# Kernel optimization log

Hardware: AMD Instinct MI355X
Metric: run time of the kernel (lower is better)

The kernel has to match this reference:

```python
"""Hybrid conditioned decoder trunk: DEPTH layers of (parallel-head-group token mixing + PEER channel mixing).

Inputs:
  x               (BATCH, SEQ, D_MODEL)  residual stream
  c               (BATCH, D_MODEL)       per-sequence conditioning vector
  rel_bias        (N_BUCKETS, N_Q_HEADS) T5 relative-position bias table, shared by all layers
  per-layer parameters stacked on a leading DEPTH axis (see setup_inputs)
Output:
  (BATCH, SEQ, D_MODEL)

Each layer:
  h   = RMSNorm(x) * (1 + scale1) + shift1                       (adaLN from c)
  P   = h @ W_in, columns split into head groups of three mixers:
        A: short gated conv      y = B * conv3(C * h_c)
        B: sliding-window GQA (window 128) + QK-norm + T5 bias + per-head sinks
        C: chunked spatial gating y = u * (tril(W_s) LN(v) + b) inside 128-position chunks
  x   = x + gate1 * (concat_g RMSNorm_g(y_g) @ W_out)
  h2  = RMSNorm(x) * (1 + scale2) + shift2
  x   = x + gate2 * PEER(h2)   (product-key retrieval over 128^2 single-neuron experts)
"""
import math
import jax, jax.numpy as jnp
from jax import lax
import numpy as np

D_MODEL = 1024
BATCH = 8
SEQ = 4096
DEPTH = 4

D_MIX = D_MODEL
HEAD_DIM = 64
N_Q_HEADS = 8
N_KV_HEADS = 2
GQA_GROUP = N_Q_HEADS // N_KV_HEADS
D_ATTN = N_Q_HEADS * HEAD_DIM
D_KV = N_KV_HEADS * HEAD_DIM
WINDOW = 128
ATT_BLOCK = 128
N_BUCKETS = 32
MAX_DISTANCE = 128
D_CONV = D_MIX // 4
CONV_WIDTH = 3
D_SGU = D_MIX // 4
SGU_GROUPS = 4
SGU_GROUP_DIM = D_SGU // SGU_GROUPS
SGU_CHUNK = 128
IN_SPLITS = (D_ATTN, D_KV, D_KV, D_CONV, D_CONV, D_CONV, D_SGU, D_SGU)
D_IN = D_ATTN + 2 * D_KV + 3 * D_CONV + 2 * D_SGU
PEER_HEADS = 8
PEER_TOPK = 16
N_KEYS = 128
N_EXPERTS = N_KEYS * N_KEYS
PEER_QDIM = 256
PEER_HALF = PEER_QDIM // 2
PEER_TOKEN_BLOCK = 128
EPS = 1e-6
NEG_INF = -1e30


def rms_norm(x, g):
    xf = x.astype(jnp.float32)
    y = xf * lax.rsqrt(jnp.mean(xf * xf, axis=-1, keepdims=True) + EPS)
    return (y * g.astype(jnp.float32)).astype(x.dtype)


def t5_causal_bucket(dist):
    max_exact = N_BUCKETS // 2
    d = jnp.maximum(dist, 0)
    log_ratio = jnp.log(jnp.maximum(d, 1).astype(jnp.float32) / max_exact) / math.log(MAX_DISTANCE / max_exact)
    large = max_exact + (log_ratio * (N_BUCKETS - max_exact)).astype(jnp.int32)
    large = jnp.minimum(large, N_BUCKETS - 1)
    return jnp.where(d < max_exact, d, large)


def sliding_window_attention(q, k, v, sink, rel_bias):
    B, S = q.shape[0], q.shape[1]
    nb = S // ATT_BLOCK
    qb = q.reshape(B, nb, ATT_BLOCK, N_KV_HEADS, GQA_GROUP, HEAD_DIM)
    kb = k.reshape(B, nb, ATT_BLOCK, N_KV_HEADS, HEAD_DIM)
    vb = v.reshape(B, nb, ATT_BLOCK, N_KV_HEADS, HEAD_DIM)

    def with_prev(t):
        prev = jnp.pad(t[:, :-1], ((0, 0), (1, 0), (0, 0), (0, 0), (0, 0)))
        return jnp.concatenate([prev, t], axis=2)

    kw, vw = with_prev(kb), with_prev(vb)
    logits = jnp.einsum('bnqkgd,bnskd->bnkgqs', qb, kw,
                        preferred_element_type=jnp.float32) * (HEAD_DIM ** -0.5)
    q_idx = jnp.arange(ATT_BLOCK)[:, None]
    s_idx = jnp.arange(2 * ATT_BLOCK)[None, :]
    dist = q_idx + ATT_BLOCK - s_idx
    in_window = (dist >= 0) & (dist < WINDOW)
    blk = jnp.arange(nb)[:, None, None]
    key_exists = (blk * ATT_BLOCK + s_idx[None] - ATT_BLOCK) >= 0
    mask = in_window[None] & key_exists
    bias = rel_bias.astype(jnp.float32)[t5_causal_bucket(dist)]
    bias = bias.transpose(2, 0, 1).reshape(N_KV_HEADS, GQA_GROUP, ATT_BLOCK, 2 * ATT_BLOCK)
    logits = jnp.where(mask[None, :, None, None], logits + bias, NEG_INF)
    sink_l = sink.astype(jnp.float32).reshape(1, 1, N_KV_HEADS, GQA_GROUP, 1, 1)
    m = jnp.maximum(jnp.max(logits, axis=-1, keepdims=True), sink_l)
    p = jnp.exp(logits - m)
    p = p / (jnp.sum(p, axis=-1, keepdims=True) + jnp.exp(sink_l - m))
    out = jnp.einsum('bnkgqs,bnskd->bnqkgd', p.astype(v.dtype), vw)
    return out.reshape(B, S, D_ATTN)


def short_conv_mixer(b_gate, c_gate, h, conv_w):
    S = h.shape[1]
    z = c_gate * h
    zp = jnp.pad(z, ((0, 0), (CONV_WIDTH - 1, 0), (0, 0)))
    conv = zp[:, 0:S] * conv_w[0]
    for j in range(1, CONV_WIDTH):
        conv = conv + zp[:, j:j + S] * conv_w[j]
    return b_gate * conv


def chunked_spatial_gating(u, v, w_s, b_s):
    B, S = u.shape[0], u.shape[1]
    nc = S // SGU_CHUNK
    vf = v.astype(jnp.float32).reshape(B, S, SGU_GROUPS, SGU_GROUP_DIM)
    mu = jnp.mean(vf, axis=-1, keepdims=True)
    var = jnp.mean(jnp.square(vf - mu), axis=-1, keepdims=True)
    vn = ((vf - mu) * lax.rsqrt(var + EPS)).astype(v.dtype)
    vn = vn.reshape(B, nc, SGU_CHUNK, SGU_GROUPS, SGU_GROUP_DIM)
    causal = jnp.tril(jnp.ones((SGU_CHUNK, SGU_CHUNK), dtype=w_s.dtype))
    w = w_s * causal[None]
    mixed = jnp.einsum('gts,bnsgc->bntgc', w, vn) + b_s.T[None, None, :, :, None]
    return u * mixed.reshape(B, S, D_SGU)


def peer_ffn(h, w_pq, sub_keys, expert_down, expert_up):
    B, S, D = h.shape
    tokens = h.reshape(-1, PEER_TOKEN_BLOCK, D)

    def block(t):
        T = t.shape[0]
        q = (t @ w_pq).reshape(T, PEER_HEADS, 2, PEER_HALF)
        s = jnp.einsum('thpk,hpnk->thpn', q, sub_keys, preferred_element_type=jnp.float32)
        top_s, top_i = lax.top_k(s, PEER_TOPK)
        cand_s = top_s[:, :, 0, :, None] + top_s[:, :, 1, None, :]
        cand_i = top_i[:, :, 0, :, None] * N_KEYS + top_i[:, :, 1, None, :]
        best_s, best_pos = lax.top_k(cand_s.reshape(T, PEER_HEADS, PEER_TOPK * PEER_TOPK), PEER_TOPK)
        experts = jnp.take_along_axis(cand_i.reshape(T, PEER_HEADS, PEER_TOPK * PEER_TOPK), best_pos, axis=-1)
        gate = jax.nn.softmax(best_s, axis=-1)
        u = expert_down[experts]
        act = jax.nn.gelu(jnp.einsum('td,thkd->thk', t, u, preferred_element_type=jnp.float32),
                          approximate=False)
        wgt = (gate * act).astype(t.dtype)
        vv = expert_up[experts]
        return jnp.einsum('thk,thkd->td', wgt, vv)

    return lax.map(block, tokens).reshape(B, S, D)


def hybrid_layer(x, c_act, rel_bias, w_ada, b_ada, norm1_g, norm2_g, w_in, q_norm_g, k_norm_g,
                 attn_sink, conv_w, sgu_w, sgu_b, out_norm_g, w_out, peer_wq, peer_sub_keys,
                 peer_down, peer_up):
    B, S = x.shape[0], x.shape[1]
    mod = (c_act @ w_ada + b_ada)[:, None, :]
    sh1, sc1, g1, sh2, sc2, g2 = jnp.split(mod, 6, axis=-1)
    h = rms_norm(x, norm1_g) * (1 + sc1) + sh1
    proj = h @ w_in
    split_pts = [int(i) for i in np.cumsum(IN_SPLITS)[:-1]]
    q, k, v, cb, cc, ch, su, sv = jnp.split(proj, split_pts, axis=-1)
    q = rms_norm(q.reshape(B, S, N_Q_HEADS, HEAD_DIM), q_norm_g)
    k = rms_norm(k.reshape(B, S, N_KV_HEADS, HEAD_DIM), k_norm_g)
    v = v.reshape(B, S, N_KV_HEADS, HEAD_DIM)
    y_attn = sliding_window_attention(q, k, v, attn_sink, rel_bias)
    y_conv = short_conv_mixer(cb, cc, ch, conv_w)
    y_sgu = chunked_spatial_gating(su, sv, sgu_w, sgu_b)
    ga, gc, gs = jnp.split(out_norm_g, [D_ATTN, D_ATTN + D_CONV])
    merged = jnp.concatenate([rms_norm(y_attn, ga), rms_norm(y_conv, gc), rms_norm(y_sgu, gs)], axis=-1)
    x = x + g1 * (merged @ w_out)
    h2 = rms_norm(x, norm2_g) * (1 + sc2) + sh2
    x = x + g2 * peer_ffn(h2, peer_wq, peer_sub_keys, peer_down, peer_up)
    return x


def setup_inputs(seed: int = 0) -> dict:
    key = jax.random.key(seed)
    ks = jax.random.split(key, 20)
    f32 = jnp.float32
    nrm = lambda k, shape, s: jax.random.normal(k, shape, f32) * s
    return {
        "x": nrm(ks[0], (BATCH, SEQ, D_MODEL), 1.0),
        "c": nrm(ks[1], (BATCH, D_MODEL), 1.0),
        "rel_bias": nrm(ks[2], (N_BUCKETS, N_Q_HEADS), 0.5),
        "w_ada": nrm(ks[3], (DEPTH, D_MODEL, 6 * D_MODEL), 0.5 * D_MODEL ** -0.5),
        "b_ada": nrm(ks[4], (DEPTH, 6 * D_MODEL), 0.02),
        "norm1_g": 1.0 + nrm(ks[5], (DEPTH, D_MODEL), 0.02),
        "norm2_g": 1.0 + nrm(ks[6], (DEPTH, D_MODEL), 0.02),
        "w_in": nrm(ks[7], (DEPTH, D_MODEL, D_IN), D_MODEL ** -0.5),
        "q_norm_g": 1.0 + nrm(ks[8], (DEPTH, HEAD_DIM), 0.02),
        "k_norm_g": 1.0 + nrm(ks[9], (DEPTH, HEAD_DIM), 0.02),
        "attn_sink": nrm(ks[10], (DEPTH, N_Q_HEADS), 0.5),
        "conv_w": nrm(ks[11], (DEPTH, CONV_WIDTH, D_CONV), CONV_WIDTH ** -0.5),
        "sgu_w": nrm(ks[12], (DEPTH, SGU_GROUPS, SGU_CHUNK, SGU_CHUNK), SGU_CHUNK ** -0.5),
        "sgu_b": 1.0 + nrm(ks[13], (DEPTH, SGU_GROUPS, SGU_CHUNK), 0.02),
        "out_norm_g": 1.0 + nrm(ks[14], (DEPTH, D_MIX), 0.02),
        "w_out": nrm(ks[15], (DEPTH, D_MIX, D_MODEL), D_MIX ** -0.5),
        "peer_wq": nrm(ks[16], (DEPTH, D_MODEL, PEER_HEADS * PEER_QDIM), D_MODEL ** -0.5),
        "peer_sub_keys": nrm(ks[17], (DEPTH, PEER_HEADS, 2, N_KEYS, PEER_HALF), PEER_HALF ** -0.5),
        "peer_down": nrm(ks[18], (DEPTH, N_EXPERTS, D_MODEL), D_MODEL ** -0.5),
        "peer_up": nrm(ks[19], (DEPTH, N_EXPERTS, D_MODEL), 0.5 * PEER_HEADS ** -0.5),
    }


def reference(x, c, rel_bias, w_ada, b_ada, norm1_g, norm2_g, w_in, q_norm_g, k_norm_g, attn_sink,
              conv_w, sgu_w, sgu_b, out_norm_g, w_out, peer_wq, peer_sub_keys, peer_down, peer_up):
    c_act = jax.nn.silu(c)
    for l in range(DEPTH):
        x = hybrid_layer(x, c_act, rel_bias, w_ada[l], b_ada[l], norm1_g[l], norm2_g[l], w_in[l],
                         q_norm_g[l], k_norm_g[l], attn_sink[l], conv_w[l], sgu_w[l], sgu_b[l],
                         out_norm_g[l], w_out[l], peer_wq[l], peer_sub_keys[l], peer_down[l], peer_up[l])
    return x
```

## Files before the change

### kernel.hip

```cpp
#include <hip/hip_runtime.h>
#include <cstdio>
#include <cstdint>
#include <hip/hip_cooperative_groups.h>
namespace cg = cooperative_groups;


namespace op {
#define DI __device__ __forceinline__
typedef unsigned short bf16_t;
typedef short bf16x8 __attribute__((ext_vector_type(8)));
typedef float f32x16 __attribute__((ext_vector_type(16)));
typedef float f32x2 __attribute__((ext_vector_type(2)));
typedef unsigned u32x4 __attribute__((ext_vector_type(4)));
typedef unsigned u32x2 __attribute__((ext_vector_type(2)));
typedef __bf16 bf16v2 __attribute__((ext_vector_type(2)));
constexpr int D = 1024, NB = 8, S = 4096, DEPTH = 4, T = NB * S, NTILE = T / 128;
constexpr float EPS = 1e-6f;
constexpr int PL_SEID = 0, PL_SWGT = 32768, PL_END = 98304, PL_RIDX = 98304;
constexpr int LDS_EPI = 32768, LDS_SSQ = 102400, LDS_RSTD1 = 110592, LDS_BIAS = 128 * 1024, LDS_BYTES = 132 * 1024;
constexpr int REP_GEMM = 1, REP_ROUTE = 1, REP_MIX = 1, REP_NORM = 1, REP_P0 = 1;
#define MFMA32(a, b, c) __builtin_amdgcn_mfma_f32_32x32x16_bf16((a), (b), (c), 0, 0, 0)

DI unsigned pk2(float lo, float hi) { f32x2 v = {lo, hi}; return __builtin_bit_cast(unsigned, __builtin_convertvector(v, bf16v2)); }
DI int opaque_v(int x) { asm volatile("" : "+v"(x)); return x; }
DI int opaque_s(int x) { asm volatile("" : "+s"(x)); return x; }
DI int crow(int reg, int hh) { return (reg & 3) + 8 * (reg >> 2) + 4 * hh; }
DI float wave_sum(float v) {
#pragma unroll
    for (int o = 1; o < 64; o <<= 1) v += __shfl_xor(v, o);
    return v;
}

DI int col_perm(int npos, int mode) {
    if (mode == 1 && npos >= 1024 && npos < 1536) { const int q = npos - 1024, w = q >> 6, nb = (q >> 5) & 1, r = q & 31; return (nb ? 1280 : 1024) + 32 * w + r; }
    return npos;
}
DI void conv_wfrag_item(const float* __restrict__ W, int N, int KB, bf16_t* __restrict__ WF, int gid, int mode) {
    const int l = gid & 63, kb = (gid >> 6) % KB, nbt = (gid >> 6) / KB, r = l & 31, hh = l >> 5;
    const int n = col_perm(nbt * 32 + r, mode);
    const float* p = W + (size_t)(kb * 16 + 8 * hh) * N + n;
    float v[8];
#pragma unroll
    for (int j = 0; j < 8; ++j) v[j] = p[(size_t)j * N];
    u32x4 o; o.x = pk2(v[0], v[1]); o.y = pk2(v[2], v[3]); o.z = pk2(v[4], v[5]); o.w = pk2(v[6], v[7]);
    *(u32x4*)(WF + (size_t)gid * 8) = o;
}

DI void norm_to_frag(const float* __restrict__ x, const float* __restrict__ g, const float* __restrict__ sh, const float* __restrict__ sc, bf16_t* __restrict__ hA, float* rstd_lds, int tile, int tid, bool have_rstd) {
    tid = opaque_v(tid); tile = opaque_s(tile);
    const int w = tid >> 6, lane = tid & 63;
    float cg[16], cs[16], ch[16];
#pragma unroll
    for (int j = 0; j < 2; ++j)
#pragma unroll
        for (int q = 0; q < 2; ++q) {
            const int c = 512 * j + 8 * lane + 4 * q;
            const float4 a = *(const float4*)(g + c), b = *(const float4*)(sc + c), d = *(const float4*)(sh + c);
            cg[8 * j + 4 * q] = a.x * (1.f + b.x); cg[8 * j + 4 * q + 1] = a.y * (1.f + b.y); cg[8 * j + 4 * q + 2] = a.z * (1.f + b.z); cg[8 * j + 4 * q + 3] = a.w * (1.f + b.w);
            ch[8 * j + 4 * q] = d.x; ch[8 * j + 4 * q + 1] = d.y; ch[8 * j + 4 * q + 2] = d.z; ch[8 * j + 4 * q + 3] = d.w;
            cs[8 * j + 4 * q] = 0.f; cs[8 * j + 4 * q + 1] = 0.f; cs[8 * j + 4 * q + 2] = 0.f; cs[8 * j + 4 * q + 3] = 0.f;
        }
    (void)cs;
#pragma unroll 4
    for (int rr = 0; rr < 16; ++rr) {
        const int row = w * 16 + rr;
        const float* xr = x + ((size_t)tile * 128 + row) * D + 8 * lane;
        float v[16];
#pragma unroll
        for (int j = 0; j < 2; ++j)
#pragma unroll
            for (int q = 0; q < 2; ++q) { const float4 a = *(const float4*)(xr + 512 * j + 4 * q); v[8 * j + 4 * q] = a.x; v[8 * j + 4 * q + 1] = a.y; v[8 * j + 4 * q + 2] = a.z; v[8 * j + 4 * q + 3] = a.w; }
        float r;
        if (have_rstd) r = rstd_lds[row];
        else {
            float ss = 0.f;
#pragma unroll
            for (int e = 0; e < 16; ++e) ss += v[e] * v[e];
            r = rsqrtf(wave_sum(ss) * (1.f / D) + EPS);
        }
        bf16_t* orow = hA + ((size_t)tile * 128 + row) * D + 8 * lane;
#pragma unroll
        for (int j = 0; j < 2; ++j) {
            u32x4 o;
            o.x = pk2(v[8 * j] * r * cg[8 * j] + ch[8 * j], v[8 * j + 1] * r * cg[8 * j + 1] + ch[8 * j + 1]);
            o.y = pk2(v[8 * j + 2] * r * cg[8 * j + 2] + ch[8 * j + 2], v[8 * j + 3] * r * cg[8 * j + 3] + ch[8 * j + 3]);
            o.z = pk2(v[8 * j + 4] * r * cg[8 * j + 4] + ch[8 * j + 4], v[8 * j + 5] * r * cg[8 * j + 5] + ch[8 * j + 5]);
            o.w = pk2(v[8 * j + 6] * r * cg[8 * j + 6] + ch[8 * j + 6], v[8 * j + 7] * r * cg[8 * j + 7] + ch[8 * j + 7]);
            *(u32x4*)(orow + 512 * j) = o;
        }
    }
}

template <int ORIENT>
DI void kloop(f32x16 (&acc)[4][2], const bf16_t* __restrict__ At, const bf16_t* __restrict__ W0, const bf16_t* __restrict__ W1, char* lds, int tid, int lane) {
    tid = opaque_v(tid); lane = opaque_v(lane);
#pragma unroll
    for (int mb = 0; mb < 4; ++mb)
#pragma unroll
        for (int nb = 0; nb < 2; ++nb)
#pragma unroll
            for (int i = 0; i < 16; ++i) acc[mb][nb][i] = 0.f;
    {
    const int c8_ = (tid >> 3) & 7, rowA_ = (tid >> 6) * 8 + (tid & 7);
    const u32x4* Ag = (const u32x4*)(At + (unsigned)(rowA_ * 1024 + c8_ * 8));
    const int ldsA_ = ((((c8_ >> 1) * 4 + (rowA_ >> 5)) * 64) + (rowA_ & 31) + 32 * (c8_ & 1)) * 16;
    const u32x4* W0g = (const u32x4*)W0 + lane;
    const u32x4* W1g = (const u32x4*)W1 + lane;
    u32x4 wq[4][2], arA[2], arB[2];
    arA[0] = Ag[0]; arA[1] = Ag[8192]; arB[0] = Ag[8]; arB[1] = Ag[8 + 8192];
#pragma unroll
    for (int kk = 0; kk < 4; ++kk) { wq[kk][0] = W0g[kk * 64]; wq[kk][1] = W1g[kk * 64]; }
    *(u32x4*)(lds + ldsA_) = arA[0]; *(u32x4*)(lds + ldsA_ + 2048) = arA[1];
    __syncthreads();
#define KL_ITER(KC, ARL, ARS) do { \
        char* cur = lds + ((KC) & 1) * 16384; \
        char* nxt = lds + (((KC) + 1) & 1) * 16384; \
        const int kn = (KC) < 15 ? (KC) + 1 : 15, k2 = (KC) < 14 ? (KC) + 2 : 15; \
        if ((KC) < 14) { ARL[0] = Ag[k2 * 8]; ARL[1] = Ag[k2 * 8 + 8192]; } \
        __builtin_amdgcn_sched_barrier(0); \
        _Pragma("unroll") for (int kk = 0; kk < 4; ++kk) { \
            bf16x8 afr[4]; \
            _Pragma("unroll") for (int mb = 0; mb < 4; ++mb) afr[mb] = *(const bf16x8*)(cur + ((kk * 4 + mb) * 64 + lane) * 16); \
            _Pragma("unroll") for (int mb = 0; mb < 4; ++mb) \
                _Pragma("unroll") for (int nb = 0; nb < 2; ++nb) { \
                    const bf16x8 wf = __builtin_bit_cast(bf16x8, wq[kk][nb]); \
                    if (ORIENT == 0) acc[mb][nb] = MFMA32(afr[mb], wf, acc[mb][nb]); \
                    else acc[mb][nb] = MFMA32(wf, afr[mb], acc[mb][nb]); \
                } \
            if ((KC) < 15) { wq[kk][0] = W0g[(kn * 4 + kk) * 64]; wq[kk][1] = W1g[(kn * 4 + kk) * 64]; } \
            __builtin_amdgcn_sched_barrier(0); \
        } \
        if ((KC) < 15) { *(u32x4*)(nxt + ldsA_) = ARS[0]; *(u32x4*)(nxt + ldsA_ + 2048) = ARS[1]; } \
        __syncthreads(); \
    } while (0)
    for (int kc = 0; kc < 16; kc += 2) { KL_ITER(kc, arA, arB); KL_ITER(kc + 1, arB, arA); }
#undef KL_ITER
    }
}

DI void epi_f32row(const f32x16 (&acc)[4][2], float* __restrict__ C, int tile, int col0, int lane) {
    lane = opaque_v(lane);
    const int r5 = lane & 31, hh = lane >> 5;
    const unsigned boff = (unsigned)((tile * 128 + 4 * hh) * 2048 + col0 + r5);
#pragma unroll
    for (int mb = 0; mb < 4; ++mb)
#pragma unroll
// ... 240 lines not shown
DI void peer_down_wave(const bf16_t* __restrict__ hA, char* lds, const unsigned char* __restrict__ TBd, const float* __restrict__ SC, int tile, int w, int lane) {
    lane = opaque_v(lane);
    const unsigned lane8 = (unsigned)lane * 8u;
    const int myu = ((lane >> 5) & 1) * 8 + ((lane >> 4) & 1) * 4 + ((lane >> 3) & 1) * 2 + ((lane >> 2) & 1);
    const unsigned short* seid = (const unsigned short*)(lds + PL_SEID) + w * 16 * 128;
    float* swgt = (float*)(lds + PL_SWGT) + w * 16 * 128;
    u32x4 haN, hbN;
    { const bf16_t* hp0 = hA + (unsigned)((tile * 128 + w * 16) * 1024 + lane * 16); haN = *(const u32x4*)hp0; hbN = *(const u32x4*)(hp0 + 8); }
    u32x2 R[2][16];
    f32x2 scv[2];
    u32x4 ID[2];
#define DOWN_IDS(P_) do { ID[0] = *(const u32x4*)(seid + (P_)); ID[1] = *(const u32x4*)(seid + (P_) + 8); } while (0)
#define DOWN_LOADS(buf, P_) do { _Pragma("unroll") for (int u_ = 0; u_ < 16; ++u_) { const unsigned pr_ = ID[u_ >> 3][(u_ >> 1) & 3]; \
        const unsigned off_ = (u_ & 1) ? rowoff_hi(pr_, 512u, lane8) : rowoff_lo(pr_, 512u, lane8); R[buf][u_] = *(const u32x2*)(TBd + off_); } \
        scv[buf] = *(const f32x2*)(SC + (unsigned)seid[(P_) + myu] * 2u); } while (0)
    DOWN_IDS(0); DOWN_LOADS(0, 0); DOWN_IDS(16);
#pragma unroll 1
    for (int tl = 0; tl < 16; ++tl) {
        const int t = tile * 128 + w * 16 + tl;
        float* gp = swgt + tl * 128;
        const u32x4 ha = haN, hb = hbN;
        const int tn = tl < 15 ? tl + 1 : tl;
        { const bf16_t* hp = hA + (unsigned)((t - tl + tn) * 1024 + lane * 16); haN = *(const u32x4*)hp; hbN = *(const u32x4*)(hp + 8); }
        unsigned hhi[2], hlo[2];
        float hscale;
        {
            const unsigned hw[8] = {ha.x, ha.y, ha.z, ha.w, hb.x, hb.y, hb.z, hb.w};
            float hf[16];
            float m = 0.f;
#pragma unroll
            for (int q = 0; q < 8; ++q) { hf[2 * q] = __uint_as_float(hw[q] << 16); hf[2 * q + 1] = __uint_as_float(hw[q] & 0xffff0000u); m = fmaxf(m, fmaxf(fabsf(hf[2 * q]), fabsf(hf[2 * q + 1]))); }
#pragma unroll
            for (int o = 1; o < 64; o <<= 1) m = fmaxf(m, __shfl_xor(m, o));
            hscale = m > 0.f ? m * (1.f / 119.f) : 1.f;
            const float inv = 1.f / hscale;
            hhi[0] = hhi[1] = hlo[0] = hlo[1] = 0u;
#pragma unroll
            for (int e = 0; e < 16; ++e) {
                const int hq = __float2int_rn(hf[e] * inv);
                const int lo = ((hq + 8) & 15) - 8, hi = (hq - lo) >> 4;
                hlo[e >> 3] |= ((unsigned)lo & 15u) << (4 * (e & 7));
                hhi[e >> 3] |= ((unsigned)hi & 15u) << (4 * (e & 7));
            }
        }
#pragma unroll
        for (int bt = 0; bt < 8; ++bt) {
            const int cur = bt & 1, nxt = cur ^ 1;
            const int p1 = bt < 7 ? tl * 128 + (bt + 1) * 16 : tn * 128;
            const int p2 = bt < 6 ? tl * 128 + (bt + 2) * 16 : tn * 128 + (bt - 6) * 16;
            DOWN_LOADS(nxt, p1);
            DOWN_IDS(p2);
            __builtin_amdgcn_sched_barrier(0);
            int part[16];
#pragma unroll
            for (int u = 0; u < 16; ++u) {
                int shi = __builtin_amdgcn_sdot8((int)R[cur][u].x, (int)hhi[0], 0, false);
                shi = __builtin_amdgcn_sdot8((int)R[cur][u].y, (int)hhi[1], shi, false);
                int slo = __builtin_amdgcn_sdot8((int)R[cur][u].x, (int)hlo[0], 0, false);
                slo = __builtin_amdgcn_sdot8((int)R[cur][u].y, (int)hlo[1], slo, false);
                part[u] = shi * 16 + slo;
            }
            int r8[8], r4[4], r2[2], r1;
            {
                const bool b5 = (lane & 32) != 0, b4 = (lane & 16) != 0, b3 = (lane & 8) != 0, b2 = (lane & 4) != 0;
#pragma unroll
                for (int q = 0; q < 8; ++q) { const int keep = b5 ? part[q + 8] : part[q], give = b5 ? part[q] : part[q + 8]; r8[q] = keep + __shfl_xor(give, 32); }
#pragma unroll
                for (int q = 0; q < 4; ++q) { const int keep = b4 ? r8[q + 4] : r8[q], give = b4 ? r8[q] : r8[q + 4]; r4[q] = keep + __shfl_xor(give, 16); }
#pragma unroll
                for (int q = 0; q < 2; ++q) { const int keep = b3 ? r4[q + 2] : r4[q], give = b3 ? r4[q] : r4[q + 2]; r2[q] = keep + __shfl_xor(give, 8); }
                { const int keep = b2 ? r2[1] : r2[0], give = b2 ? r2[0] : r2[1]; r1 = keep + __shfl_xor(give, 4); }
                r1 += __shfl_xor(r1, 2); r1 += __shfl_xor(r1, 1);
            }
            if ((lane & 3) == 0) {
                const float a = (float)r1 * (scv[cur].x * hscale);
                const float wv_ = gp[bt * 16 + myu] * (0.5f * a * (1.f + erff(a * 0.70710678118654752f))) * scv[cur].y;
                ((unsigned*)gp)[bt * 16 + myu] = (unsigned)__builtin_bit_cast(unsigned short, (_Float16)wv_);
            }
        }
    }
#undef DOWN_IDS
#undef DOWN_LOADS
}
DI void peer_up_wave(char* lds, const unsigned char* __restrict__ TBu, const float* __restrict__ g2b, float* __restrict__ x, int tile, int w, int lane) {
    lane = opaque_v(lane);
    const unsigned lane8 = (unsigned)lane * 8u;
    const unsigned short* seid = (const unsigned short*)(lds + PL_SEID) + w * 16 * 128;
    const unsigned* swgt = (const unsigned*)(lds + PL_SWGT) + w * 16 * 128;
    u32x2 RA[16], RB[16];
    u32x4 ID[2], WA[4], WB[4];
#define UP_IDS(P_) do { ID[0] = *(const u32x4*)(seid + (P_)); ID[1] = *(const u32x4*)(seid + (P_) + 8); } while (0)
#define UP_WTS(W, P_) do { _Pragma("unroll") for (int q_ = 0; q_ < 4; ++q_) W[q_] = *(const u32x4*)(swgt + (P_) + 4 * q_); } while (0)
#define UP_LOADS(R) do { _Pragma("unroll") for (int u_ = 0; u_ < 16; ++u_) { const unsigned pr_ = ID[u_ >> 3][(u_ >> 1) & 3]; \
        const unsigned off_ = (u_ & 1) ? rowoff_hi(pr_, 512u, lane8) : rowoff_lo(pr_, 512u, lane8); R[u_] = *(const u32x2*)(TBu + off_); } } while (0)
#define UP_COMPUTE(R, W, K) do { _Pragma("unroll") for (int u_ = 0; u_ < 16; ++u_) { \
        const unsigned wd_ = W[u_ >> 2][u_ & 3]; const h16x2 wp_ = __builtin_bit_cast(h16x2, wd_); const h16x2 w2_ = (h16x2){wp_.x, wp_.x}; \
        _Pragma("unroll") for (int q_ = 0; q_ < 4; ++q_) { acc[K][q_] = __builtin_elementwise_fma(w2_, fp4h(R[u_].x, q_), acc[K][q_]); acc[K][4 + q_] = __builtin_elementwise_fma(w2_, fp4h(R[u_].y, q_), acc[K][4 + q_]); } } } while (0)
    UP_IDS(0); UP_LOADS(RA); UP_IDS(16); UP_WTS(WA, 0);
    for (int r = 0; r < 2; ++r) {
        h16x2 acc[8][8];
#pragma unroll
        for (int k = 0; k < 8; ++k)
#pragma unroll
            for (int q = 0; q < 8; ++q) acc[k][q] = (h16x2){(_Float16)0.f, (_Float16)0.f};
#pragma unroll
        for (int k = 0; k < 8; ++k) {
            const int tk = r * 8 + k, tn = tk < 15 ? tk + 1 : 15;
#pragma unroll 1
            for (int i = 0; i < 4; ++i) {
                const int pa = tk * 128 + i * 32;
                const int pn = i < 3 ? pa + 32 : tn * 128;
                UP_LOADS(RB); UP_WTS(WB, pa + 16); UP_IDS(pn);
                __builtin_amdgcn_sched_barrier(0);
                UP_COMPUTE(RA, WA, k);
                UP_LOADS(RA); UP_WTS(WA, pn); UP_IDS(pn + 16);
                __builtin_amdgcn_sched_barrier(0);
                UP_COMPUTE(RB, WB, k);
            }
        }
#pragma unroll
        for (int k = 0; k < 8; ++k) {
            const int t = tile * 128 + w * 16 + r * 8 + k;
            float4* xp = (float4*)(x + (size_t)t * D + lane * 16);
            const float4* gq = (const float4*)(g2b + lane * 16);
            float ssx = 0.f;
#pragma unroll
            for (int q = 0; q < 4; ++q) {
                float4 xv = xp[q]; const float4 gv = gq[q];
                xv.x += gv.x * (float)acc[k][2 * q].x; xv.y += gv.y * (float)acc[k][2 * q].y; xv.z += gv.z * (float)acc[k][2 * q + 1].x; xv.w += gv.w * (float)acc[k][2 * q + 1].y;
                xp[q] = xv;
                ssx += xv.x * xv.x + xv.y * xv.y + xv.z * xv.z + xv.w * xv.w;
            }
            ssx = wave_sum(ssx);
            if (lane == 0) ((float*)(lds + LDS_RSTD1))[w * 16 + r * 8 + k] = rsqrtf(ssx * (1.f / D) + EPS);
        }
    }
#undef UP_IDS
#undef UP_WTS
#undef UP_LOADS
#undef UP_COMPUTE
}

DI void epi_qk(f32x16 (&acc)[4][2], const float* __restrict__ gain, float scale, bf16_t* __restrict__ dst, int lane) {
    lane = opaque_v(lane);
    const int hh = lane >> 5;
    float gv[2][16];
#pragma unroll
    for (int nb = 0; nb < 2; ++nb)
#pragma unroll
        for (int i = 0; i < 16; ++i) gv[nb][i] = gain[nb * 32 + (i & 3) + 8 * (i >> 2) + 4 * hh] * scale;
#pragma unroll
    for (int mb = 0; mb < 4; ++mb) {
        float ss = 0.f;
#pragma unroll
        for (int nb = 0; nb < 2; ++nb)
#pragma unroll
            for (int i = 0; i < 16; ++i) ss += acc[mb][nb][i] * acc[mb][nb][i];
        ss += __shfl_xor(ss, 32);
        const float r = rsqrtf(ss * (1.f / 64.f) + EPS);
#pragma unroll
        for (int nb = 0; nb < 2; ++nb)
#pragma unroll
            for (int s = 0; s < 2; ++s) {
                const f32x16& a = acc[mb][nb];
                u32x4 o;
                o.x = pk2(a[8 * s] * r * gv[nb][8 * s], a[8 * s + 1] * r * gv[nb][8 * s + 1]);
                o.y = pk2(a[8 * s + 2] * r * gv[nb][8 * s + 2], a[8 * s + 3] * r * gv[nb][8 * s + 3]);
                o.z = pk2(a[8 * s + 4] * r * gv[nb][8 * s + 4], a[8 * s + 5] * r * gv[nb][8 * s + 5]);
                o.w = pk2(a[8 * s + 6] * r * gv[nb][8 * s + 6], a[8 * s + 7] * r * gv[nb][8 * s + 7]);
                *(u32x4*)(dst + ((unsigned)(((nb * 2 + s) * 4 + mb) * 64 + lane)) * 8) = o;
            }
    }
}
DI void epi_v(const f32x16 (&acc)[4][2], bf16_t* __restrict__ dst, int lane) {
    lane = opaque_v(lane);
#pragma unroll
    for (int nb = 0; nb < 2; ++nb)
#pragma unroll
        for (int mb = 0; mb < 4; ++mb)
#pragma unroll
            for (int s = 0; s < 2; ++s) {
                const f32x16& a = acc[mb][nb];
                u32x4 o; o.x = pk2(a[8 * s], a[8 * s + 1]); o.y = pk2(a[8 * s + 2], a[8 * s + 3]); o.z = pk2(a[8 * s + 4], a[8 * s + 5]); o.w = pk2(a[8 * s + 6], a[8 * s + 7]);
                *(u32x4*)(dst + ((unsigned)(((nb * 4 + mb) * 2 + s) * 64 + lane)) * 8) = o;
            }
}
DI void epi_row(const f32x16 (&acc)[4][2], bf16_t* __restrict__ dst, int ld, int lane) {
    lane = opaque_v(lane);
    const int r5 = lane & 31, hh = lane >> 5;
#pragma unroll
    for (int mb = 0; mb < 4; ++mb)
#pragma unroll
        for (int nb = 0; nb < 2; ++nb)
#pragma unroll
            for (int gq = 0; gq < 4; ++gq) {
                const f32x16& a = acc[mb][nb];
                u32x2 o; o.x = pk2(a[4 * gq], a[4 * gq + 1]); o.y = pk2(a[4 * gq + 2], a[4 * gq + 3]);
                *(u32x2*)(dst + (unsigned)((mb * 32 + r5) * ld + nb * 32 + 8 * gq + 4 * hh)) = o;
            }
}
DI void epi_z(const f32x16 (&acc)[4][2], bf16_t* __restrict__ dst, int lane) {
    lane = opaque_v(lane);
    const int r5 = lane & 31, hh = lane >> 5;
#pragma unroll
    for (int mb = 0; mb < 4; ++mb)
#pragma unroll
        for (int gq = 0; gq < 4; ++gq) {
            const f32x16 &a = acc[mb][0], &b = acc[mb][1];
            u32x2 o; o.x = pk2(a[4 * gq] * b[4 * gq], a[4 * gq + 1] * b[4 * gq + 1]); o.y = pk2(a[4 * gq + 2] * b[4 * gq + 2], a[4 * gq + 3] * b[4 * gq + 3]);
            *(u32x2*)(dst + (unsigned)((mb * 32 + r5) * 256 + 8 * gq + 4 * hh)) = o;
        }
}
DI void epi_su_park(const f32x16 (&acc)[4][2], unsigned* lds_su, int lane) {
    lane = opaque_v(lane);
#pragma unroll
    for (int mb = 0; mb < 4; ++mb)
#pragma unroll
// ... 305 lines not shown
constexpr size_t WS_SEID = 569 * MiB;
constexpr size_t WS_SWGT = 585 * MiB;
constexpr size_t WS_OFFS = 601 * MiB;
constexpr size_t WS_FLAGS = 601 * MiB + 512 * 1024;
constexpr size_t WS_END = 730 * MiB;
static_assert(PL_END <= LDS_RSTD1, "expert-phase lists overlap persistent LDS state");

__global__ __launch_bounds__(512) void hybrid_fwd(Params P) {
    extern __shared__ __attribute__((aligned(16))) char lds[];
    cg::grid_group grid = cg::this_grid();
    const int tid = threadIdx.x, lane = tid & 63, w = __builtin_amdgcn_readfirstlane(tid >> 6);
    const int nblk = gridDim.x, hwb = blockIdx.x;
    const int bid = (nblk == NTILE) ? (hwb & 7) * 32 + (hwb >> 3) : hwb;
    char* ws = P.ws;
    float* mod = (float*)(ws + WS_MOD);
    float* modp = (float*)(ws + WS_MODP);
    bf16_t* WinF = (bf16_t*)(ws + WS_WIN); bf16_t* WoutF = (bf16_t*)(ws + WS_WOUT); bf16_t* WpqF = (bf16_t*)(ws + WS_WPQ);
    bf16_t* KeysF = (bf16_t*)(ws + WS_KEYS); bf16_t* SWF = (bf16_t*)(ws + WS_SWF);
    float* SC = (float*)(ws + WS_SC); unsigned char* TBd = (unsigned char*)(ws + WS_TB); unsigned char* TBu = TBd + 32 * MiB;
    bf16_t* hA = (bf16_t*)(ws + WS_HA);
    bf16_t* OR = (bf16_t*)(ws + WS_OR); bf16_t* QPF = (bf16_t*)(ws + WS_QPF);
    int* ridx = (int*)(ws + WS_RIDX); float* rgate = (float*)(ws + WS_RGATE);
    float* bias_lds = (float*)(lds + LDS_BIAS);
    unsigned* flags = (unsigned*)(ws + WS_FLAGS);

    {
        float* ca = (float*)lds;
        if (tid == 0) for (int tile = bid; tile < NTILE; tile += nblk) __hip_atomic_store(flags + tile, 0u, __ATOMIC_RELAXED, __HIP_MEMORY_SCOPE_AGENT);
        for (int i = tid; i < 8192; i += 512) { const float v = P.c[i]; ca[i] = v / (1.f + __expf(-v)); }
        for (int i = tid; i < 1024; i += 512) bias_lds[i] = P.rel_bias[t5_bucket(i & 127) * 8 + (i >> 7)];
        __syncthreads();
        for (int it = bid; it < 768; it += nblk) {
            const int jc = it % 12, l = (it / 12) & 3, ks = it / 48;
            const int j = jc * 512 + tid;
            const float* wp = P.w_ada + ((size_t)l * 1024 + ks * 64) * 6144 + j;
            float acc[8];
#pragma unroll
            for (int b = 0; b < 8; ++b) acc[b] = 0.f;
#pragma unroll 4
            for (int i = 0; i < 64; ++i) {
                const float wv = wp[(size_t)i * 6144];
#pragma unroll
                for (int b = 0; b < 8; ++b) acc[b] += ca[b * 1024 + ks * 64 + i] * wv;
            }
#pragma unroll
            for (int b = 0; b < 8; ++b) modp[((size_t)(ks * 4 + l) * 8 + b) * 6144 + j] = acc[b];
        }
        const int gthreads = nblk * 512, gtid = bid * 512 + tid;
        for (int rep = 0; rep < REP_P0; ++rep)
        for (int l = 0; l < DEPTH; ++l) {
            for (int g = gtid; g < 64 * 64 * 64; g += gthreads) conv_wfrag_item(P.w_in + (size_t)l * 1024 * 2048, 2048, 64, WinF + (size_t)l * 2097152, g, 1);
            for (int g = gtid; g < 32 * 64 * 64; g += gthreads) conv_wfrag_item(P.w_out + (size_t)l * 1024 * 1024, 1024, 64, WoutF + (size_t)l * 1048576, g, 0);
            for (int g = gtid; g < 64 * 64 * 64; g += gthreads) conv_wfrag_item(P.peer_wq + (size_t)l * 1024 * 2048, 2048, 64, WpqF + (size_t)l * 2097152, g, 0);
            for (int g = gtid; g < 32768; g += gthreads) conv_keys_item(P.peer_sub_keys + (size_t)l * 262144, KeysF + (size_t)l * 262144, g);
            for (int g = gtid; g < 8192; g += gthreads) conv_sguw_item(P.sgu_w + (size_t)l * 65536, SWF + (size_t)l * 65536, g);
        }
        const int gwaves = nblk * 8, gw = bid * 8 + w;
        for (int rep = 0; rep < REP_P0; ++rep)
        for (int r = gw; r < DEPTH * 16384 * 2; r += gwaves) {
            const int which = r & 1, le = r >> 1;
            conv_table_row((which ? P.peer_up : P.peer_down) + (size_t)le * D, (which ? TBu : TBd) + (size_t)le * 512, SC + (size_t)le * 2 + which, lane, which == 0);
        }
    }
    grid.sync();
    for (int tile = bid; tile < NTILE; tile += nblk) {
        const int b = tile >> 5;
        for (int l = 0; l < DEPTH; ++l)
            for (int j = tid; j < 6144; j += 512) {
                float v = P.b_ada[l * 6144 + j];
#pragma unroll
                for (int ks = 0; ks < 16; ++ks) v += modp[((size_t)(ks * 4 + l) * 8 + b) * 6144 + j];
                mod[((size_t)l * 8 + b) * 6144 + j] = v;
            }
    }
    __syncthreads();

    for (int l = 0; l < DEPTH; ++l) {
        const float* xin = l == 0 ? P.x : P.out;
        InProjOut IO;
        IO.QF = (bf16_t*)(ws + WS_QF); IO.KF2 = (bf16_t*)(ws + WS_KF2 + (size_t)l * 8 * MiB); IO.VF = (bf16_t*)(ws + WS_VF + (size_t)l * 8 * MiB);
        IO.CBR = (bf16_t*)(ws + WS_CBR); IO.ZR = (bf16_t*)(ws + WS_ZR + (size_t)l * 16 * MiB); IO.YS = (bf16_t*)(ws + WS_YS);
        for (int tile = bid; tile < NTILE; tile += nblk) {
            const float* mb_ = mod + ((size_t)l * 8 + (tile >> 5)) * 6144;
            const bool have1 = l > 0 && nblk == NTILE;
            if (have1) { if (tid < 128) ((float*)lds)[tid] = ((const float*)(lds + LDS_RSTD1))[tid]; __syncthreads(); }
            norm_to_frag(xin, P.norm1_g + l * D, mb_ + 0, mb_ + 1024, hA, (float*)lds, tile, tid, have1);
            __syncthreads();
            for (int rep = 0; rep < REP_GEMM; ++rep) inproj_tile(hA + (size_t)tile * 131072, WinF + (size_t)l * 2097152, P.q_norm_g + l * 64, P.k_norm_g + l * 64, SWF + (size_t)l * 65536, P.sgu_b + l * 512, IO, lds, tile, tid);
            asm volatile("s_waitcnt vmcnt(0)" ::: "memory");
            __syncthreads();
            if (tid == 0) {
                __builtin_amdgcn_fence(__ATOMIC_RELEASE, "agent");
                asm volatile("s_waitcnt vmcnt(0)" ::: "memory");
                __hip_atomic_store(flags + tile, (unsigned)(l + 1), __ATOMIC_RELAXED, __HIP_MEMORY_SCOPE_AGENT);
            }
        }
        for (int tile = bid; tile < NTILE; tile += nblk) {
            const float* mb_ = mod + ((size_t)l * 8 + (tile >> 5)) * 6144;
            if ((tile & 31) != 0) {
                if (tid == 0) {
                    unsigned spins = 0;
                    while (__hip_atomic_load(flags + tile - 1, __ATOMIC_RELAXED, __HIP_MEMORY_SCOPE_AGENT) < (unsigned)(l + 1) && ++spins < (1u << 24)) __builtin_amdgcn_s_sleep(2);
                    __builtin_amdgcn_fence(__ATOMIC_ACQUIRE, "agent");
                    asm volatile("s_waitcnt vmcnt(0)" ::: "memory");
                }
                __syncthreads();
            }
            for (int rep = 0; rep < REP_MIX; ++rep) {
            attn_tile(IO.QF, IO.KF2, IO.VF, lds, bias_lds, P.attn_sink + l * 8, OR, tile, tid);
            __syncthreads();
            merge_tile(OR, IO.CBR, IO.ZR, IO.YS, P.conv_w + l * 768, P.out_norm_g + l * D, hA, tile, tid);
            __syncthreads();
            }
            {
                const bf16_t* At = hA + (size_t)tile * 131072;
                const bf16_t* WF = WoutF + (size_t)l * 1048576;
                for (int pass = 0; pass < 2; ++pass) {
                    f32x16 acc[4][2];
                    const int nbt0 = pass * 16 + w * 2;
                    kloop<0>(acc, At, WF + (size_t)nbt0 * 32768, WF + (size_t)(nbt0 + 1) * 32768, lds, tid, lane);
                    epi_resid(acc, xin, P.out, mb_ + 2048, (float*)(lds + LDS_EPI) + w * 2176, (float*)(lds + LDS_SSQ) + (pass * 8 + w) * 128, tile, pass * 512 + w * 64, lane);
                }
            }
            __syncthreads();
            if (tid < 128) { const float* sq = (const float*)(lds + LDS_SSQ); float ssum = 0.f;
#pragma unroll
                for (int c = 0; c < 16; ++c) ssum += sq[c * 128 + tid];
                ((float*)lds)[tid] = rsqrtf(ssum * (1.f / D) + EPS); }
            __syncthreads();
            norm_to_frag(P.out, P.norm2_g + l * D, mb_ + 3072, mb_ + 4096, hA, (float*)lds, tile, tid, true);
            __syncthreads();
            {
                const bf16_t* At = hA + (size_t)tile * 131072;
                const bf16_t* WF = WpqF + (size_t)l * 2097152;
                for (int rep = 0; rep < REP_GEMM; ++rep)
                for (int pass = 0; pass < 4; ++pass) {
                    f32x16 acc[4][2];
                    const int nbt0 = pass * 16 + w * 2;
                    kloop<1>(acc, At, WF + (size_t)nbt0 * 32768, WF + (size_t)(nbt0 + 1) * 32768, lds, tid, lane);
                    epi_qpf(acc, QPF, tile, nbt0, lane);
                }
            }
            __syncthreads();
            for (int rep = 0; rep < REP_ROUTE; ++rep) { route_tile(QPF, KeysF + (size_t)l * 262144, lds, (unsigned char*)lds + PL_RIDX, tile, tid); __syncthreads(); }
            peer_down_wave(hA, lds, TBd + (size_t)l * 16384 * 512, SC + (size_t)l * 32768, tile, w, lane);
            __syncthreads();
            peer_up_wave(lds, TBu + (size_t)l * 16384 * 512, mb_ + 5120, P.out, tile, w, lane);
            __syncthreads();
        }
    }
}
}

extern "C" void kernel_launch(void* const* d_in, const int* in_sizes, int n_in, void* d_out, int out_size, void* d_ws, size_t ws_size, hipStream_t stream) {
    using namespace op;
    static int grid_blocks = 0;
    if (!grid_blocks) {
        int dev = 0, cus = 0, per_cu = 0;
        (void)hipGetDevice(&dev);
        (void)hipDeviceGetAttribute(&cus, hipDeviceAttributeMultiprocessorCount, dev);
        (void)hipFuncSetAttribute((const void*)hybrid_fwd, hipFuncAttributeMaxDynamicSharedMemorySize, LDS_BYTES);
        (void)hipOccupancyMaxActiveBlocksPerMultiprocessor(&per_cu, (const void*)hybrid_fwd, 512, LDS_BYTES);
        if (per_cu < 1) per_cu = 1;
        grid_blocks = cus * per_cu;
        if (grid_blocks > NTILE) grid_blocks = NTILE;
        if (ws_size < WS_END) { fprintf(stderr, "kernel_launch: workspace too small (%zu < %zu)\n", ws_size, (size_t)WS_END); grid_blocks = -1; }
    }
    if (grid_blocks < 0) return;
    Params p{};
    p.x = (const float*)d_in[0]; p.c = (const float*)d_in[1]; p.rel_bias = (const float*)d_in[2]; p.w_ada = (const float*)d_in[3]; p.b_ada = (const float*)d_in[4];
    p.norm1_g = (const float*)d_in[5]; p.norm2_g = (const float*)d_in[6]; p.w_in = (const float*)d_in[7]; p.q_norm_g = (const float*)d_in[8]; p.k_norm_g = (const float*)d_in[9];
    p.attn_sink = (const float*)d_in[10]; p.conv_w = (const float*)d_in[11]; p.sgu_w = (const float*)d_in[12]; p.sgu_b = (const float*)d_in[13]; p.out_norm_g = (const float*)d_in[14];
    p.w_out = (const float*)d_in[15]; p.peer_wq = (const float*)d_in[16]; p.peer_sub_keys = (const float*)d_in[17]; p.peer_down = (const float*)d_in[18]; p.peer_up = (const float*)d_in[19];
    p.out = (float*)d_out; p.ws = (char*)d_ws;
    void* args[] = {&p};
    hipError_t e = hipLaunchCooperativeKernel((const void*)hybrid_fwd, dim3(grid_blocks), dim3(512), args, LDS_BYTES, stream);
    if (e != hipSuccess) fprintf(stderr, "kernel_launch: cooperative launch failed: %s (grid %d)\n", hipGetErrorString(e), grid_blocks);
}
```

Baseline: 4.525 ms.

## Fuse next-layer norm1 into PEER up-projection epilogue with per-token accumulation

The PEER up-projection now runs one token at a time with a single accumulator set. After updating the residual it immediately computes the next layer's adaLN RMSNorm and writes the bf16 normalized activations to hA. This removes the separate norm_to_frag pass, and its re-read of x, at the start of every layer after the first. It also shrinks the live half-precision accumulator array, and raises the unroll factor in norm_to_frag. The risk is that the fused write must match the hA layout norm_to_frag produced, and per-token residual loads sit inside the gather loop.

```diff
diff --git a/kernel.hip b/kernel.hip
--- a/kernel.hip
+++ b/kernel.hip
@@ -61,7 +61,7 @@
             cs[8 * j + 4 * q] = 0.f; cs[8 * j + 4 * q + 1] = 0.f; cs[8 * j + 4 * q + 2] = 0.f; cs[8 * j + 4 * q + 3] = 0.f;
         }
     (void)cs;
-#pragma unroll 4
+#pragma unroll 8
     for (int rr = 0; rr < 16; ++rr) {
         const int row = w * 16 + rr;
         const float* xr = x + ((size_t)tile * 128 + row) * D + 8 * lane;
@@ -468,7 +468,8 @@
 #undef DOWN_IDS
 #undef DOWN_LOADS
 }
-DI void peer_up_wave(char* lds, const unsigned char* __restrict__ TBu, const float* __restrict__ g2b, float* __restrict__ x, int tile, int w, int lane) {
+DI void peer_up_wave(char* lds, const unsigned char* __restrict__ TBu, const float* __restrict__ g2b, float* __restrict__ x, int tile, int w, int lane,
+                     bf16_t* __restrict__ hAn, const float* __restrict__ g1n, const float* __restrict__ sh1n, const float* __restrict__ sc1n) {
     lane = opaque_v(lane);
     const unsigned lane8 = (unsigned)lane * 8u;
     const unsigned short* seid = (const unsigned short*)(lds + PL_SEID) + w * 16 * 128;
@@ -483,42 +484,57 @@
         const unsigned wd_ = W[u_ >> 2][u_ & 3]; const h16x2 wp_ = __builtin_bit_cast(h16x2, wd_); const h16x2 w2_ = (h16x2){wp_.x, wp_.x}; \
         _Pragma("unroll") for (int q_ = 0; q_ < 4; ++q_) { acc[K][q_] = __builtin_elementwise_fma(w2_, fp4h(R[u_].x, q_), acc[K][q_]); acc[K][4 + q_] = __builtin_elementwise_fma(w2_, fp4h(R[u_].y, q_), acc[K][4 + q_]); } } } while (0)
     UP_IDS(0); UP_LOADS(RA); UP_IDS(16); UP_WTS(WA, 0);
-    for (int r = 0; r < 2; ++r) {
-        h16x2 acc[8][8];
-#pragma unroll
-        for (int k = 0; k < 8; ++k)
-#pragma unroll
-            for (int q = 0; q < 8; ++q) acc[k][q] = (h16x2){(_Float16)0.f, (_Float16)0.f};
-#pragma unroll
-        for (int k = 0; k < 8; ++k) {
-            const int tk = r * 8 + k, tn = tk < 15 ? tk + 1 : 15;
+    float4 gv[4];
+#pragma unroll
+    for (int q = 0; q < 4; ++q) gv[q] = ((const float4*)(g2b + lane * 16))[q];
+    float4 cg[4], ch[4];
+#pragma unroll
+    for (int q = 0; q < 4; ++q) {
+        cg[q] = (float4){0.f, 0.f, 0.f, 0.f}; ch[q] = cg[q];
+        if (hAn) { const float4 a = ((const float4*)(g1n + lane * 16))[q], b = ((const float4*)(sc1n + lane * 16))[q]; ch[q] = ((const float4*)(sh1n + lane * 16))[q];
+                   cg[q].x = a.x * (1.f + b.x); cg[q].y = a.y * (1.f + b.y); cg[q].z = a.z * (1.f + b.z); cg[q].w = a.w * (1.f + b.w); }
+    }
 #pragma unroll 1
-            for (int i = 0; i < 4; ++i) {
-                const int pa = tk * 128 + i * 32;
-                const int pn = i < 3 ? pa + 32 : tn * 128;
-                UP_LOADS(RB); UP_WTS(WB, pa + 16); UP_IDS(pn);
-                __builtin_amdgcn_sched_barrier(0);
-                UP_COMPUTE(RA, WA, k);
-                UP_LOADS(RA); UP_WTS(WA, pn); UP_IDS(pn + 16);
-                __builtin_amdgcn_sched_barrier(0);
-                UP_COMPUTE(RB, WB, k);
-            }
-        }
-#pragma unroll
-        for (int k = 0; k < 8; ++k) {
-            const int t = tile * 128 + w * 16 + r * 8 + k;
-            float4* xp = (float4*)(x + (size_t)t * D + lane * 16);
-            const float4* gq = (const float4*)(g2b + lane * 16);
-            float ssx = 0.f;
-#pragma unroll
-            for (int q = 0; q < 4; ++q) {
-                float4 xv = xp[q]; const float4 gv = gq[q];
-                xv.x += gv.x * (float)acc[k][2 * q].x; xv.y += gv.y * (float)acc[k][2 * q].y; xv.z += gv.z * (float)acc[k][2 * q + 1].x; xv.w += gv.w * (float)acc[k][2 * q + 1].y;
-                xp[q] = xv;
-                ssx += xv.x * xv.x + xv.y * xv.y + xv.z * xv.z + xv.w * xv.w;
-            }
-            ssx = wave_sum(ssx);
-            if (lane == 0) ((float*)(lds + LDS_RSTD1))[w * 16 + r * 8 + k] = rsqrtf(ssx * (1.f / D) + EPS);
+    for (int tk = 0; tk < 16; ++tk) {
+        const int tn = tk < 15 ? tk + 1 : 15;
+        float4* xp = (float4*)(x + (size_t)(unsigned)((tile * 128 + w * 16 + tk) * D + lane * 16));
+        float4 xv[4];
+#pragma unroll
+        for (int q = 0; q < 4; ++q) xv[q] = xp[q];
+        h16x2 acc[1][8];
+#pragma unroll
+        for (int q = 0; q < 8; ++q) acc[0][q] = (h16x2){(_Float16)0.f, (_Float16)0.f};
+#pragma unroll 1
+        for (int i = 0; i < 4; ++i) {
+            const int pa = tk * 128 + i * 32;
+            const int pn = i < 3 ? pa + 32 : tn * 128;
+            UP_LOADS(RB); UP_WTS(WB, pa + 16); UP_IDS(pn);
+            __builtin_amdgcn_sched_barrier(0);
+            UP_COMPUTE(RA, WA, 0);
+            UP_LOADS(RA); UP_WTS(WA, pn); UP_IDS(pn + 16);
+            __builtin_amdgcn_sched_barrier(0);
+            UP_COMPUTE(RB, WB, 0);
+        }
+        float ssx = 0.f;
+#pragma unroll
+        for (int q = 0; q < 4; ++q) {
+            xv[q].x += gv[q].x * (float)acc[0][2 * q].x; xv[q].y += gv[q].y * (float)acc[0][2 * q].y; xv[q].z += gv[q].z * (float)acc[0][2 * q + 1].x; xv[q].w += gv[q].w * (float)acc[0][2 * q + 1].y;
+            xp[q] = xv[q];
+            ssx += xv[q].x * xv[q].x + xv[q].y * xv[q].y + xv[q].z * xv[q].z + xv[q].w * xv[q].w;
+        }
+        ssx = wave_sum(ssx);
+        if (hAn) {
+            const float rs = rsqrtf(ssx * (1.f / D) + EPS);
+            bf16_t* orow = hAn + (size_t)(unsigned)((tile * 128 + w * 16 + tk) * D + lane * 16);
+#pragma unroll
+            for (int j = 0; j < 2; ++j) {
+                u32x4 o;
+                o.x = pk2(xv[2 * j].x * rs * cg[2 * j].x + ch[2 * j].x, xv[2 * j].y * rs * cg[2 * j].y + ch[2 * j].y);
+                o.y = pk2(xv[2 * j].z * rs * cg[2 * j].z + ch[2 * j].z, xv[2 * j].w * rs * cg[2 * j].w + ch[2 * j].w);
+                o.z = pk2(xv[2 * j + 1].x * rs * cg[2 * j + 1].x + ch[2 * j + 1].x, xv[2 * j + 1].y * rs * cg[2 * j + 1].y + ch[2 * j + 1].y);
+                o.w = pk2(xv[2 * j + 1].z * rs * cg[2 * j + 1].z + ch[2 * j + 1].z, xv[2 * j + 1].w * rs * cg[2 * j + 1].w + ch[2 * j + 1].w);
+                *(u32x4*)(orow + 8 * j) = o;
+            }
         }
     }
 #undef UP_IDS
@@ -990,10 +1006,10 @@
         IO.CBR = (bf16_t*)(ws + WS_CBR); IO.ZR = (bf16_t*)(ws + WS_ZR + (size_t)l * 16 * MiB); IO.YS = (bf16_t*)(ws + WS_YS);
         for (int tile = bid; tile < NTILE; tile += nblk) {
             const float* mb_ = mod + ((size_t)l * 8 + (tile >> 5)) * 6144;
-            const bool have1 = l > 0 && nblk == NTILE;
-            if (have1) { if (tid < 128) ((float*)lds)[tid] = ((const float*)(lds + LDS_RSTD1))[tid]; __syncthreads(); }
-            norm_to_frag(xin, P.norm1_g + l * D, mb_ + 0, mb_ + 1024, hA, (float*)lds, tile, tid, have1);
-            __syncthreads();
+            if (l == 0) {
+                norm_to_frag(xin, P.norm1_g + l * D, mb_ + 0, mb_ + 1024, hA, (float*)lds, tile, tid, false);
+                __syncthreads();
+            }
             for (int rep = 0; rep < REP_GEMM; ++rep) inproj_tile(hA + (size_t)tile * 131072, WinF + (size_t)l * 2097152, P.q_norm_g + l * 64, P.k_norm_g + l * 64, SWF + (size_t)l * 65536, P.sgu_b + l * 512, IO, lds, tile, tid);
             asm volatile("s_waitcnt vmcnt(0)" ::: "memory");
             __syncthreads();
@@ -1053,7 +1069,10 @@
             for (int rep = 0; rep < REP_ROUTE; ++rep) { route_tile(QPF, KeysF + (size_t)l * 262144, lds, (unsigned char*)lds + PL_RIDX, tile, tid); __syncthreads(); }
             peer_down_wave(hA, lds, TBd + (size_t)l * 16384 * 512, SC + (size_t)l * 32768, tile, w, lane);
             __syncthreads();
-            peer_up_wave(lds, TBu + (size_t)l * 16384 * 512, mb_ + 5120, P.out, tile, w, lane);
+            {
+                const float* mbn = mod + ((size_t)(l + 1 < DEPTH ? l + 1 : l) * 8 + (tile >> 5)) * 6144;
+                peer_up_wave(lds, TBu + (size_t)l * 16384 * 512, mb_ + 5120, P.out, tile, w, lane, l + 1 < DEPTH ? hA : nullptr, P.norm1_g + (l + 1 < DEPTH ? l + 1 : l) * D, mbn + 0, mbn + 1024);
+            }
             __syncthreads();
         }
     }
```

Result: no change. 4.450 ms (-1.7%).
